# Performance work log

Hardware: AMD Instinct MI355X
Metric: run time of the kernel (lower is better)

Reference implementation:

```python
"""Hybrid decoder layer with parallel head groups (Hymba-style integration).

Inputs:
  x            (BATCH, SEQ, D_MODEL) float32 residual stream
  attn_norm    (DEPTH, D_MODEL)            RMSNorm gain before the mixer
  w_in         (DEPTH, D_MODEL, 3*MIX_WIDTH) single combined q/k/v projection for all head groups
  lambda_q1/k1/q2/k2 (DEPTH, HEAD_DIM)     differential-attention lambda re-parameterisation
  diff_subln   (DEPTH, 2*HEAD_DIM)         headwise RMSNorm gain of differential heads
  sb_subln     (DEPTH, HEAD_DIM)           headwise RMSNorm gain of stick-breaking heads
  w_out        (DEPTH, MIX_WIDTH, D_MODEL) single output projection over concatenated heads
  mlp_norm     (DEPTH, D_MODEL)            RMSNorm gain before the MLP
  w_up         (DEPTH, D_MODEL, D_FF)      squared-ReLU MLP up projection
  w_down       (DEPTH, D_FF, D_MODEL)      MLP down projection
  final_norm   (D_MODEL,)                  final RMSNorm gain
Output: (BATCH, SEQ, D_MODEL)
"""
import math
import jax, jax.numpy as jnp
from jax import lax
import numpy as np

D_MODEL = 1024
BATCH = 16
SEQ = 2048
DEPTH = 1

HEAD_DIM = 64
DIFF_WIDTH = D_MODEL // 2
N_DIFF_HEADS = DIFF_WIDTH // (2 * HEAD_DIM)
SB_WIDTH = D_MODEL - DIFF_WIDTH
N_SB_HEADS = SB_WIDTH // HEAD_DIM
MIX_WIDTH = DIFF_WIDTH + SB_WIDTH
D_FF = 4 * D_MODEL
Q_BLOCK = 128
EPS = 1e-6
LAMBDA_STD = 0.1


def rmsnorm(x, gain):
    xf = x.astype(jnp.float32)
    inv = lax.rsqrt(jnp.mean(xf * xf, axis=-1, keepdims=True) + EPS)
    return (xf * inv * gain.astype(jnp.float32)).astype(x.dtype)


def lambda_init_fn(layer_idx):
    return 0.8 - 0.6 * math.exp(-0.3 * layer_idx)


def alibi_slopes(n_heads):
    return jnp.asarray([2.0 ** (-8.0 * (h + 1) / n_heads) for h in range(n_heads)], dtype=jnp.float32)


def diff_attn_block(q1, q2, k1, k2, v, lam, slopes, q0):
    tq, tk = q1.shape[2], k1.shape[2]
    qpos = q0 + jnp.arange(tq)
    kpos = jnp.arange(tk)
    dist = (qpos[:, None] - kpos[None, :]).astype(jnp.float32)
    causal = dist >= 0
    bias = -slopes[:, None, None] * dist
    scale = 1.0 / math.sqrt(HEAD_DIM)

    def probs(q, k):
        s = jnp.einsum('bhqd,bhkd->bhqk', q, k).astype(jnp.float32) * scale + bias
        s = jnp.where(causal, s, -jnp.inf)
        return jax.nn.softmax(s, axis=-1)

    a = probs(q1, k1) - lam * probs(q2, k2)
    return jnp.einsum('bhqk,bhkd->bhqd', a.astype(v.dtype), v)


def stick_breaking_block(q, k, v, q0):
    tq, tk = q.shape[2], k.shape[2]
    qpos = q0 + jnp.arange(tq)
    kpos = jnp.arange(tk)
    strict = kpos[None, :] < qpos[:, None]
    z = jnp.einsum('bhqd,bhkd->bhqk', q, k).astype(jnp.float32) * (1.0 / math.sqrt(HEAD_DIM))
    log_beta = jax.nn.log_sigmoid(z)
    log_om = jnp.where(strict, jax.nn.log_sigmoid(-z), 0.0)
    later = lax.cumsum(log_om, axis=3, reverse=True) - log_om
    w = jnp.where(strict, jnp.exp(log_beta + later), 0.0)
    return jnp.einsum('bhqk,bhkd->bhqd', w.astype(v.dtype), v)


def to_heads(t, n_heads, dim):
    b, s, _ = t.shape
    return t.reshape(b, s, n_heads, dim).transpose(0, 2, 1, 3)


def hybrid_mixer(h, w_in, lq1, lk1, lq2, lk2, diff_g, sb_g, w_out, layer_idx):
    b, s, _ = h.shape
    proj = jnp.einsum('bsd,de->bse', h, w_in)
    dq, dk, dv, sq, sk, sv = jnp.split(
        proj, np.cumsum([DIFF_WIDTH, DIFF_WIDTH, DIFF_WIDTH, SB_WIDTH, SB_WIDTH])[:].tolist(), axis=-1)
    dq = to_heads(dq, 2 * N_DIFF_HEADS, HEAD_DIM)
    dk = to_heads(dk, 2 * N_DIFF_HEADS, HEAD_DIM)
    q1, q2 = dq[:, 0::2], dq[:, 1::2]
    k1, k2 = dk[:, 0::2], dk[:, 1::2]
    dv = to_heads(dv, N_DIFF_HEADS, 2 * HEAD_DIM)
    sq = to_heads(sq, N_SB_HEADS, HEAD_DIM)
    sk = to_heads(sk, N_SB_HEADS, HEAD_DIM)
    sv = to_heads(sv, N_SB_HEADS, HEAD_DIM)

    lam_init = lambda_init_fn(layer_idx)
    lam = (jnp.exp(jnp.sum(lq1.astype(jnp.float32) * lk1.astype(jnp.float32)))
           - jnp.exp(jnp.sum(lq2.astype(jnp.float32) * lk2.astype(jnp.float32)))
           + lam_init)
    slopes = alibi_slopes(N_DIFF_HEADS)

    diff_out, sb_out = [], []
    for i in range(s // Q_BLOCK):
        q0 = i * Q_BLOCK
        qe = q0 + Q_BLOCK
        diff_out.append(diff_attn_block(q1[:, :, q0:qe], q2[:, :, q0:qe], k1[:, :, :qe], k2[:, :, :qe],
                                        dv[:, :, :qe], lam, slopes, q0))
        sb_out.append(stick_breaking_block(sq[:, :, q0:qe], sk[:, :, :qe], sv[:, :, :qe], q0))
    diff_o = jnp.concatenate(diff_out, axis=2)
    sb_o = jnp.concatenate(sb_out, axis=2)

    diff_o = rmsnorm(diff_o, diff_g) * (1.0 - lam_init)
    sb_o = rmsnorm(sb_o, sb_g)
    diff_o = diff_o.transpose(0, 2, 1, 3).reshape(b, s, DIFF_WIDTH)
    sb_o = sb_o.transpose(0, 2, 1, 3).reshape(b, s, SB_WIDTH)
    mixed = jnp.concatenate([diff_o, sb_o], axis=-1)
    return jnp.einsum('bse,ed->bsd', mixed, w_out)


def setup_inputs(seed: int = 0) -> dict:
    key = jax.random.key(seed)
    ks = jax.random.split(key, 14)
    f32 = jnp.float32
    n = jax.random.normal
    return {
        "x": n(ks[0], (BATCH, SEQ, D_MODEL), f32),
        "attn_norm": 1.0 + 0.02 * n(ks[1], (DEPTH, D_MODEL), f32),
        "w_in": n(ks[2], (DEPTH, D_MODEL, 3 * MIX_WIDTH), f32) * D_MODEL ** -0.5,
        "lambda_q1": LAMBDA_STD * n(ks[3], (DEPTH, HEAD_DIM), f32),
        "lambda_k1": LAMBDA_STD * n(ks[4], (DEPTH, HEAD_DIM), f32),
        "lambda_q2": LAMBDA_STD * n(ks[5], (DEPTH, HEAD_DIM), f32),
        "lambda_k2": LAMBDA_STD * n(ks[6], (DEPTH, HEAD_DIM), f32),
        "diff_subln": 1.0 + 0.02 * n(ks[7], (DEPTH, 2 * HEAD_DIM), f32),
        "sb_subln": 1.0 + 0.02 * n(ks[8], (DEPTH, HEAD_DIM), f32),
        "w_out": n(ks[9], (DEPTH, MIX_WIDTH, D_MODEL), f32) * MIX_WIDTH ** -0.5,
        "mlp_norm": 1.0 + 0.02 * n(ks[10], (DEPTH, D_MODEL), f32),
        "w_up": n(ks[11], (DEPTH, D_MODEL, D_FF), f32) * D_MODEL ** -0.5,
        "w_down": n(ks[12], (DEPTH, D_FF, D_MODEL), f32) * D_FF ** -0.5,
        "final_norm": 1.0 + 0.02 * n(ks[13], (D_MODEL,), f32),
    }


def reference(x, attn_norm, w_in, lambda_q1, lambda_k1, lambda_q2, lambda_k2, diff_subln, sb_subln,
              w_out, mlp_norm, w_up, w_down, final_norm):
    h = x
    for l in range(DEPTH):
        a = rmsnorm(h, attn_norm[l])
        h = h + hybrid_mixer(a, w_in[l], lambda_q1[l], lambda_k1[l], lambda_q2[l], lambda_k2[l],
                             diff_subln[l], sb_subln[l], w_out[l], l)
        m = rmsnorm(h, mlp_norm[l])
        u = jnp.square(jax.nn.relu(jnp.einsum('bsd,df->bsf', m, w_up[l])))
        h = h + jnp.einsum('bsf,fd->bsd', u, w_down[l])
    return rmsnorm(h, final_norm)
```

## Files before the change

### kernel.hip

```cpp
#include <hip/hip_runtime.h>
#include <hip/hip_cooperative_groups.h>
#include <cstdio>
#include <cstdint>
namespace cg = cooperative_groups;
namespace pg8 {
#define PG8_LAS __attribute__((address_space(3)))
typedef unsigned short bf16_t;
typedef short bf16x8 __attribute__((ext_vector_type(8)));
typedef float f32x4 __attribute__((ext_vector_type(4)));
typedef unsigned u32x4 __attribute__((ext_vector_type(4)));
constexpr int BM = 256, BK = 64, HALF = 128, HTB = HALF * BK * 2  , STAGE_BYTES = 8 * HTB, NXCD = 8, WGM = 8;

__host__ __device__ __forceinline__ int lds_byte(int r, int c) { const int st = (r >> 4) * 2 + (c >> 5), rr = r & 15, cc = c & 31, ob = rr * 64 + cc * 2; return st * 1024 + (ob ^ (((ob >> 9) & 1) << 5)); }
__host__ __device__ __forceinline__ void stage_rc(int b, int& R, int& C) { const int st = b / 1024, sb = b % 1024, swz = sb ^ (((sb >> 9) & 1) << 5); R = (st >> 1) * 16 + swz / 64; C = (st & 1) * 32 + (swz % 64) / 2; }
__host__ __device__ __forceinline__ int perm32(int rho) { const int n = rho >> 4, i = rho & 15; return 8 * (i >> 2) + 4 * n + (i & 3); }

struct Unit { int pm, pn; };
struct Gemm { const bf16_t* A; const bf16_t* Bt; int M, N, K; };

struct StaticOrder {
    int nM, nN, nwg, G, c;
    __host__ __device__ void init(int M, int N, int G_, int c_) { nM = M / BM; nN = N / BM; nwg = nM * nN; G = G_; c = c_; }
    __host__ __device__ bool next(int i, Unit& u) const {
        const long L = (long)i * G + c; if (L >= nwg) return false;
        int wgid = (int)L; { const int q = nwg / NXCD, r = nwg % NXCD, xcd = wgid % NXCD, off = wgid / NXCD; wgid = (xcd < r ? xcd * (q + 1) : r * (q + 1) + (xcd - r) * q) + off; }
        const int nig = WGM * nN, gid = wgid / nig, fm = gid * WGM, gsz = (nM - fm) < WGM ? (nM - fm) : WGM;
        u.pm = fm + ((wgid % nig) % gsz); u.pn = (wgid % nig) / gsz; return true;
    }
    __device__ __forceinline__ void a_ready(const Unit&) const {}
    __device__ __forceinline__ void done(const Unit&) const {}
};

__device__ __forceinline__ unsigned cvt_pk_bf16(float lo, float hi) { unsigned r; asm volatile("v_cvt_pk_bf16_f32 %0, %1, %2" : "=v"(r) : "v"(lo), "v"(hi)); return r; }
typedef unsigned u32x2 __attribute__((ext_vector_type(2)));
struct EpiBf16Plain {
    static constexpr bool PERM = true, AFTER_DRAIN = false;
    bf16_t* O; int ldc;
    __device__ __forceinline__ void operator()(const f32x4 (&acc)[2][2][4][2], const Unit& u, int wr, int wc, int fr, int fq) const {
        const int row0 = u.pm * BM + wr * 64 + fr; const int col0 = u.pn * BM + wc * 32 + 8 * fq;
#pragma unroll
        for (int ai = 0; ai < 2; ++ai)
#pragma unroll
            for (int m = 0; m < 4; ++m) { bf16_t* rowp = O + (size_t)(row0 + ai * HALF + m * 16) * ldc + col0;
#pragma unroll
                for (int bj = 0; bj < 2; ++bj) { const f32x4 v0 = acc[ai][bj][m][0], v1 = acc[ai][bj][m][1];
                    u32x4 w; w.x = cvt_pk_bf16(v0[0], v0[1]); w.y = cvt_pk_bf16(v0[2], v0[3]); w.z = cvt_pk_bf16(v1[0], v1[1]); w.w = cvt_pk_bf16(v1[2], v1[3]);
                    *(u32x4*)(rowp + bj * HALF) = w; } }
    }
};
struct EpiSqRelu {
    static constexpr bool PERM = true, AFTER_DRAIN = false;
    bf16_t* O; int ldc; const float* ss;
    __device__ __forceinline__ void operator()(const f32x4 (&acc)[2][2][4][2], const Unit& u, int wr, int wc, int fr, int fq) const {
        const int row0 = u.pm * BM + wr * 64 + fr; const int col0 = u.pn * BM + wc * 32 + 8 * fq;
#pragma unroll
        for (int ai = 0; ai < 2; ++ai)
#pragma unroll
            for (int m = 0; m < 4; ++m) { const int row = row0 + ai * HALF + m * 16; bf16_t* rowp = O + (size_t)row * ldc + col0;
                const float sv = __hip_atomic_load(ss + row, __ATOMIC_RELAXED, __HIP_MEMORY_SCOPE_AGENT);
                const float inv = rsqrtf(sv * (1.0f / 1024.0f) + 1e-6f), inv2 = inv * inv;
#pragma unroll
                for (int bj = 0; bj < 2; ++bj) { f32x4 v0 = acc[ai][bj][m][0], v1 = acc[ai][bj][m][1];
#pragma unroll
                    for (int e = 0; e < 4; ++e) { const float a = fmaxf(v0[e], 0.f), b = fmaxf(v1[e], 0.f); v0[e] = a * a * inv2; v1[e] = b * b * inv2; }
                    u32x4 w; w.x = cvt_pk_bf16(v0[0], v0[1]); w.y = cvt_pk_bf16(v0[2], v0[3]); w.z = cvt_pk_bf16(v1[0], v1[1]); w.w = cvt_pk_bf16(v1[2], v1[3]);
                    *(u32x4*)(rowp + bj * HALF) = w; } }
    }
};
struct EpiResid {
    static constexpr bool PERM = false, AFTER_DRAIN = false;
    const float* base; float* out; bf16_t* ob; float* ss; int ldc;
    __device__ __forceinline__ void operator()(const f32x4 (&acc)[2][2][4][2], const Unit& u, int wr, int wc, int fr, int fq) const {
        const int col0 = u.pn * BM + wc * 32 + 4 * fq;
#pragma unroll
        for (int ai = 0; ai < 2; ++ai)
#pragma unroll
            for (int m = 0; m < 4; ++m) { const int r = u.pm * BM + ai * HALF + wr * 64 + m * 16 + fr; const size_t off = (size_t)r * ldc + col0; float s = 0.f;
#pragma unroll
                for (int bj = 0; bj < 2; ++bj)
#pragma unroll
                    for (int n = 0; n < 2; ++n) { const f32x4 bs = *(const f32x4*)(base + off + bj * HALF + n * 16); const f32x4 o = bs + acc[ai][bj][m][n];
                        *(f32x4*)(out + off + bj * HALF + n * 16) = o; s += (o[0] * o[0] + o[1] * o[1]) + (o[2] * o[2] + o[3] * o[3]);
                        if (ob) { u32x2 w; w.x = cvt_pk_bf16(o[0], o[1]); w.y = cvt_pk_bf16(o[2], o[3]); *(u32x2*)(ob + off + bj * HALF + n * 16) = w; } }
                s += __shfl_xor(s, 16); s += __shfl_xor(s, 32);
                if (fq == 0) (void)__hip_atomic_fetch_add(ss + r, s, __ATOMIC_RELAXED, __HIP_MEMORY_SCOPE_AGENT); }
    }
};

template <class Epi, class Sched, bool ALIGN_EPI = false, bool SP2 = false>
__device__ __forceinline__ void gemm_phase(PG8_LAS unsigned char* lds, const Gemm g, const Sched& S, const Epi& E) {
    const int tid = threadIdx.x, wid = __builtin_amdgcn_readfirstlane(tid >> 6), lane = tid & 63, wr = wid >> 2, wc = wid & 3, fr = lane & 15, fq = lane >> 4;
    const int K = g.K, nt = K / BK;
    unsigned voffA[2], voffB[2];
#pragma unroll
    for (int i = 0; i < 2; ++i) { int R, C; stage_rc(tid * 16 + i * 8192, R, C); const int Rb = Epi::PERM ? ((R & ~31) + perm32(R & 31)) : R;
        voffA[i] = (unsigned)(R * K + C) * 2u; voffB[i] = (unsigned)(Rb * K + C) * 2u; }
    const size_t kstep = (size_t)(BK * 2);
    const size_t hstep = (size_t)HALF * K * 2;
    const size_t tstep = 2 * hstep;
    const unsigned ldsw = (unsigned)wid * 1024u;
    const int aoff = lds_byte(wr * 64 + fr, fq * 8), boff = lds_byte(wc * 32 + fr, fq * 8);
#define PG8_SA(b, h) (((b) * 2 + (h)) * HTB)
#define PG8_SB(b, h) ((4 + (b) * 2 + (h)) * HTB)
#define PG8_STAGE(bufoff, gbase, voff) do { _Pragma("unroll") for (int _i = 0; _i < 2; ++_i) \
        __builtin_amdgcn_global_load_lds((const unsigned*)((const char*)(gbase) + (voff)[_i]), (PG8_LAS unsigned*)(lds + (bufoff) + ldsw + _i * 8192), 16, 0, 0); } while (0)
#define PG8_LDA(dst, b, h) do { _Pragma("unroll") for (int m = 0; m < 4; ++m) _Pragma("unroll") for (int k = 0; k < 2; ++k) dst[m][k] = *(const PG8_LAS bf16x8*)(lds + PG8_SA(b, h) + aoff + m * 2048 + k * 1024); } while (0)
#define PG8_LDB(dst, b, h) do { _Pragma("unroll") for (int n = 0; n < 2; ++n) _Pragma("unroll") for (int k = 0; k < 2; ++k) dst[n][k] = *(const PG8_LAS bf16x8*)(lds + PG8_SB(b, h) + boff + n * 2048 + k * 1024); } while (0)
#define PG8_MMA(ai, bj, At, Bt) do { __builtin_amdgcn_s_setprio(1); _Pragma("unroll") for (int m = 0; m < 4; ++m) _Pragma("unroll") for (int n = 0; n < 2; ++n) _Pragma("unroll") for (int k = 0; k < 2; ++k) \
        acc[ai][bj][m][n] = __builtin_amdgcn_mfma_f32_16x16x32_bf16(Bt[n][k], At[m][k], acc[ai][bj][m][n], 0, 0, 0); __builtin_amdgcn_s_setprio(0); } while (0)
#define PG8_WAIT_V(n) asm volatile("s_waitcnt vmcnt(" #n ")" ::: "memory")
#define PG8_WAIT_L(n) asm volatile("s_waitcnt lgkmcnt(" #n ")" ::: "memory")
#define PG8_BAR __builtin_amdgcn_s_barrier()
#define PG8_SCHED __builtin_amdgcn_sched_barrier(0)
    Unit cur, nxt; int ui = 0;
    if (!S.next(0, cur)) return;
    f32x4 acc[2][2][4][2];
#pragma unroll
    for (int a = 0; a < 2; ++a)
#pragma unroll
        for (int b = 0; b < 2; ++b)
#pragma unroll
            for (int m = 0; m < 4; ++m)
#pragma unroll
                for (int n = 0; n < 2; ++n) acc[a][b][m][n] = (f32x4){0.f, 0.f, 0.f, 0.f};
    bf16x8 At[4][2], B0[2][2], B1[2][2];
    const char* cA = (const char*)g.A + (size_t)cur.pm * tstep; const char* cB = (const char*)g.Bt + (size_t)cur.pn * tstep;
    S.a_ready(cur);
    if constexpr (SP2) {
        PG8_STAGE(PG8_SB(0, 0), cB, voffB); PG8_STAGE(PG8_SB(0, 1), cB + hstep, voffB); PG8_STAGE(PG8_SA(0, 0), cA, voffA); PG8_STAGE(PG8_SA(0, 1), cA + hstep, voffA);
        if (wr == 1) PG8_BAR;
        PG8_WAIT_V(2); PG8_BAR;
        PG8_STAGE(PG8_SB(1, 0), cB + kstep, voffB); PG8_STAGE(PG8_SA(1, 0), cA + kstep, voffA); PG8_STAGE(PG8_SB(1, 1), cB + hstep + kstep, voffB);
        PG8_WAIT_V(6); PG8_BAR;
    } else {
        PG8_STAGE(PG8_SB(0, 0), cB, voffB); PG8_STAGE(PG8_SA(0, 0), cA, voffA); PG8_STAGE(PG8_SB(0, 1), cB + hstep, voffB); PG8_STAGE(PG8_SA(0, 1), cA + hstep, voffA);
        if (wr == 1) PG8_BAR;
        PG8_WAIT_V(4); PG8_BAR;
        PG8_STAGE(PG8_SB(1, 0), cB + kstep, voffB); PG8_STAGE(PG8_SA(1, 0), cA + kstep, voffA); PG8_STAGE(PG8_SB(1, 1), cB + hstep + kstep, voffB);
        PG8_WAIT_V(6); PG8_BAR;
    }
    for (;;) {
        const bool has_next = S.next(ui + 1, nxt);
        const char* nA = has_next ? (const char*)g.A + (size_t)nxt.pm * tstep : cA; const char* nB = has_next ? (const char*)g.Bt + (size_t)nxt.pn * tstep : cB;
        for (int t = 0; t < nt; t += 2) {
            const bool last = (t == nt - 2);
            const char* a1 = cA + (size_t)(t + 1) * kstep;
            const char* a2 = last ? nA : cA + (size_t)(t + 2) * kstep; const char* b2 = last ? nB : cB + (size_t)(t + 2) * kstep;
            const char* a3 = a2 + kstep; const char* b3 = b2 + kstep;
            if (last && has_next) S.a_ready(nxt);
            if constexpr (SP2) {
            PG8_LDB(B0, 0, 0); PG8_LDB(B1, 0, 1); PG8_SCHED; PG8_LDA(At, 0, 0); PG8_STAGE(PG8_SA(1, 1), a1 + hstep, voffA);
            PG8_WAIT_V(8); PG8_WAIT_L(0); PG8_BAR; PG8_MMA(0, 0, At, B0); PG8_MMA(0, 1, At, B1); PG8_BAR; PG8_SCHED;
            PG8_LDA(At, 0, 1); PG8_STAGE(PG8_SB(0, 0), b2, voffB); PG8_STAGE(PG8_SB(0, 1), b2 + hstep, voffB); PG8_STAGE(PG8_SA(0, 0), a2, voffA);
            PG8_WAIT_V(8); PG8_WAIT_L(0); PG8_BAR; PG8_MMA(1, 0, At, B0); PG8_MMA(1, 1, At, B1); PG8_BAR; PG8_SCHED;
            PG8_LDB(B0, 1, 0); PG8_LDB(B1, 1, 1); PG8_SCHED; PG8_LDA(At, 1, 0); PG8_STAGE(PG8_SA(0, 1), a2 + hstep, voffA);
            PG8_WAIT_V(8); PG8_WAIT_L(0); PG8_BAR; PG8_MMA(0, 0, At, B0); PG8_MMA(0, 1, At, B1); PG8_BAR; PG8_SCHED;
            PG8_LDA(At, 1, 1); PG8_STAGE(PG8_SB(1, 0), b3, voffB); PG8_STAGE(PG8_SB(1, 1), b3 + hstep, voffB); PG8_STAGE(PG8_SA(1, 0), a3, voffA);
            PG8_WAIT_V(8); PG8_WAIT_L(0); PG8_BAR; PG8_MMA(1, 0, At, B0); PG8_MMA(1, 1, At, B1); PG8_BAR; PG8_SCHED;
            } else {
            PG8_LDB(B0, 0, 0); PG8_SCHED; PG8_LDA(At, 0, 0); PG8_STAGE(PG8_SA(1, 1), a1 + hstep, voffA);
            PG8_WAIT_L(8); PG8_BAR; PG8_WAIT_L(0); PG8_MMA(0, 0, At, B0); PG8_BAR; PG8_SCHED;
            PG8_LDB(B1, 0, 1); PG8_STAGE(PG8_SB(0, 0), b2, voffB);
            PG8_BAR; PG8_WAIT_L(0); PG8_MMA(0, 1, At, B1); PG8_BAR;
            PG8_LDA(At, 0, 1); PG8_STAGE(PG8_SA(0, 0), a2, voffA);
            PG8_BAR; PG8_WAIT_L(0); PG8_MMA(1, 0, At, B0); PG8_BAR; PG8_SCHED;
            PG8_STAGE(PG8_SB(0, 1), b2 + hstep, voffB);
            PG8_WAIT_V(6); PG8_BAR; PG8_MMA(1, 1, At, B1); PG8_BAR;
            PG8_LDB(B0, 1, 0); PG8_SCHED; PG8_LDA(At, 1, 0); PG8_STAGE(PG8_SA(0, 1), a2 + hstep, voffA);
            PG8_WAIT_L(8); PG8_BAR; PG8_WAIT_L(0); PG8_MMA(0, 0, At, B0); PG8_BAR; PG8_SCHED;
            PG8_LDB(B1, 1, 1); PG8_STAGE(PG8_SB(1, 0), b3, voffB);
            PG8_BAR; PG8_WAIT_L(0); PG8_MMA(0, 1, At, B1); PG8_BAR;
            PG8_LDA(At, 1, 1); PG8_STAGE(PG8_SA(1, 0), a3, voffA);
            PG8_BAR; PG8_WAIT_L(0); PG8_MMA(1, 0, At, B0); PG8_BAR; PG8_SCHED;
            PG8_STAGE(PG8_SB(1, 1), b3 + hstep, voffB);
            PG8_WAIT_V(6); PG8_BAR; PG8_MMA(1, 1, At, B1); PG8_BAR;
            }
        }
        if constexpr (ALIGN_EPI) { if (wr == 0) PG8_BAR; }
        if constexpr (!Epi::AFTER_DRAIN) { E(acc, cur, wr, wc, fr, fq); S.done(cur); }
        if (!has_next) break;
#pragma unroll
        for (int a = 0; a < 2; ++a)
#pragma unroll
            for (int b = 0; b < 2; ++b)
#pragma unroll
                for (int m = 0; m < 4; ++m)
#pragma unroll
                    for (int n = 0; n < 2; ++n) acc[a][b][m][n] = (f32x4){0.f, 0.f, 0.f, 0.f};
        cur = nxt; cA = nA; cB = nB; ++ui;
        if constexpr (ALIGN_EPI) { if (wr == 1) PG8_BAR; }
    }
    PG8_WAIT_V(0);
    if constexpr (!ALIGN_EPI) { if (wr == 0) PG8_BAR; }
    PG8_BAR;
    if constexpr (Epi::AFTER_DRAIN) { E.fused(acc, cur, wr, wc, fr, fq, lds, wid, lane); S.done(cur); }
#undef PG8_SA
#undef PG8_SB
#undef PG8_STAGE
#undef PG8_LDA
#undef PG8_LDB
#undef PG8_MMA
#undef PG8_WAIT_V
#undef PG8_WAIT_L
#undef PG8_BAR
#undef PG8_SCHED
}
}
#ifndef PG8_SP2
#define PG8_SP2 true
#endif
#ifndef PG8_ALIGN
#define PG8_ALIGN true
#endif
constexpr int NWAVES = 8;
constexpr int BATCH = 16, SEQ = 2048, D = 1024, FF = 4096, NPROJ = 3072;
constexpr int M = BATCH * SEQ;
constexpr float EPS = 1e-6f;
constexpr int C_DQ = 0, C_DK = 512, C_DV = 1024, C_SQ = 1536, C_SK = 2048, C_SV = 2560;
constexpr size_t MiB = 1u << 20;
constexpr size_t WS_CTL = 0, CTL_ZERO_BYTES = 1 * MiB;
constexpr size_t WS_SS1 = 0, WS_SS2 = 256 * 1024;
constexpr size_t WS_WQKV = 2 * MiB, WS_WO = 8 * MiB, WS_W1 = 10 * MiB, WS_W2 = 18 * MiB;
constexpr size_t WS_XN = 32 * MiB;
constexpr size_t WS_PROJ = 96 * MiB;
constexpr size_t WS_MIX = 288 * MiB;
constexpr size_t WS_U = 96 * MiB;
constexpr size_t WS_END = 352 * MiB;
constexpr int RING_OFF = 0, RING_BYTES = 131072;
constexpr int LDS_BYTES = 147456;

#define GAS __attribute__((address_space(1)))
#define LAS __attribute__((address_space(3)))
typedef unsigned short bf16;
typedef unsigned v4u __attribute__((ext_vector_type(4)));
typedef float f32x4 __attribute__((ext_vector_type(4)));
#define LDS_WAIT() asm volatile("s_waitcnt lgkmcnt(0)" ::: "memory")
__device__ __forceinline__ unsigned f2bf(float f) { unsigned u = __builtin_bit_cast(unsigned, f); return (u + 0x7fffu + ((u >> 16) & 1u)) >> 16; }
__device__ __forceinline__ unsigned pk2(float lo, float hi) { return f2bf(lo) | (f2bf(hi) << 16); }
__device__ __forceinline__ float bflo(unsigned w) { return __builtin_bit_cast(float, w << 16); }
__device__ __forceinline__ float bfhi(unsigned w) { return __builtin_bit_cast(float, w & 0xffff0000u); }

struct Frame {
    LAS unsigned char* lds;
    int tid, lane, wave, vcu, G;
};
__device__ __forceinline__ float wave_sum(float v) {
#pragma unroll
    for (int o = 1; o < 64; o <<= 1) v += __shfl_xor(v, o);
    return v;
}
__device__ __forceinline__ void p0_transpose_item(const float* W, int K, int N, bf16* WT, const float* ks, LAS float* scr, int item, int lane) {
    const int nblk = N / 32, kb = item / nblk, nb = item % nblk, k0 = 64 * kb, n0 = 32 * nb;
#pragma unroll 8
    for (int i = 0; i < 32; ++i) { const int kk = 2 * i + (lane >> 5); float v = W[(size_t)(k0 + kk) * N + n0 + (lane & 31)]; if (ks) v *= ks[k0 + kk]; scr[kk * 33 + (lane & 31)] = v; }
    LDS_WAIT(); asm volatile("" ::: "memory");
    const int c = lane & 7;
#pragma unroll
    for (int j = 0; j < 4; ++j) { const int n = (lane >> 3) + 8 * j; const LAS float* s = scr + (8 * c) * 33 + n;
        v4u o; o.x = pk2(s[0 * 33], s[1 * 33]); o.y = pk2(s[2 * 33], s[3 * 33]); o.z = pk2(s[4 * 33], s[5 * 33]); o.w = pk2(s[6 * 33], s[7 * 33]);
        *(GAS v4u*)(WT + (size_t)(n0 + n) * K + k0 + 8 * c) = o; }
    LDS_WAIT(); asm volatile("" ::: "memory");
}
__device__ __forceinline__ void rms_row_to_bf16(int lane, const float* xrow, const float* g, bf16* orow) {
    const GAS f32x4* xr = (const GAS f32x4*)xrow + lane; const GAS f32x4* gr = (const GAS f32x4*)g + lane;
    f32x4 v[4]; float s = 0.f;
#pragma unroll
    for (int j = 0; j < 4; ++j) { v[j] = xr[64 * j]; s += (v[j].x * v[j].x + v[j].y * v[j].y) + (v[j].z * v[j].z + v[j].w * v[j].w); }
    const float inv = rsqrtf(wave_sum(s) * (1.f / D) + EPS);
    GAS unsigned long long* o8 = (GAS unsigned long long*)orow + lane;
#pragma unroll
    for (int j = 0; j < 4; ++j) { const f32x4 gg = gr[64 * j];
        o8[64 * j] = (unsigned long long)pk2(v[j].x * inv * gg.x, v[j].y * inv * gg.y) | ((unsigned long long)pk2(v[j].z * inv * gg.z, v[j].w * inv * gg.w) << 32); }
}
struct Args { const float* in[14]; float* out; unsigned char* ws; int ph_lo, ph_hi, coop, pad; };

__device__ __forceinline__ void p0_prologue(Frame& F, const Args& a) {
    LAS float* scr = (LAS float*)(F.lds + RING_OFF + F.wave * 16384);
    const int gw = F.vcu * NWAVES + F.wave, NGW = F.G * NWAVES;
    unsigned char* ws = a.ws;
    constexpr int I_IN = (D / 64) * (NPROJ / 32), I_O = (D / 64) * (D / 32), I_1 = (D / 64) * (FF / 32), I_2 = (FF / 64) * (D / 32);
    constexpr int NITEMS = I_IN + I_O + I_1 + I_2;
    for (int it = gw; it < NITEMS; it += NGW) {
        int r = it;
        if (r < I_IN) { p0_transpose_item(a.in[2], D, NPROJ, (bf16*)(ws + WS_WQKV), nullptr, scr, r, F.lane); continue; } r -= I_IN;
        if (r < I_O) { p0_transpose_item(a.in[9], D, D, (bf16*)(ws + WS_WO), nullptr, scr, r, F.lane); continue; } r -= I_O;
        if (r < I_1) { p0_transpose_item(a.in[11], D, FF, (bf16*)(ws + WS_W1), a.in[10], scr, r, F.lane); continue; } r -= I_1;
        p0_transpose_item(a.in[12], FF, D, (bf16*)(ws + WS_W2), nullptr, scr, r, F.lane);
    }
    for (int m = gw; m < M; m += NGW) rms_row_to_bf16(F.lane, a.in[0] + (size_t)m * D, a.in[1], (bf16*)(ws + WS_XN) + (size_t)m * D);
}
__device__ __forceinline__ void p6_final(Frame& F, const Args& a, float* dst) {
    const int gw = F.vcu * NWAVES + F.wave, NGW = F.G * NWAVES;
    const float* ss2 = (const float*)(a.ws + WS_SS2); const GAS f32x4* gr = (const GAS f32x4*)a.in[13] + F.lane;
    f32x4 gg[4];
#pragma unroll
    for (int j = 0; j < 4; ++j) gg[j] = gr[64 * j];
    for (int m = gw; m < M; m += NGW) {
        const float inv = rsqrtf(__hip_atomic_load(ss2 + m, __ATOMIC_RELAXED, __HIP_MEMORY_SCOPE_AGENT) * (1.f / D) + EPS);
        const GAS f32x4* o = (const GAS f32x4*)(a.out + (size_t)m * D) + F.lane; GAS f32x4* w = (GAS f32x4*)(dst + (size_t)m * D) + F.lane;
#pragma unroll
        for (int j = 0; j < 4; ++j) { f32x4 v = o[64 * j]; v = v * inv * gg[j]; w[64 * j] = v; }
    }
}
typedef unsigned u32x4g __attribute__((ext_vector_type(4)));
__device__ __forceinline__ float lam_of(const float* lq1, const float* lk1, const float* lq2, const float* lk2) {
    float s1 = 0.f, s2 = 0.f;
    for (int i = 0; i < 64; ++i) { s1 += lq1[i] * lk1[i]; s2 += lq2[i] * lk2[i]; }
    return __expf(s1) - __expf(s2) + 0.2f;
}
namespace mixer {
typedef short bf16x8 __attribute__((ext_vector_type(8)));
typedef short s16x4 __attribute__((ext_vector_type(4)));
typedef short v4i16_t __attribute__((ext_vector_type(4)));
typedef float f32x16 __attribute__((ext_vector_type(16)));
typedef unsigned u32x4 __attribute__((ext_vector_type(4)));
typedef unsigned u32x2 __attribute__((ext_vector_type(2)));
typedef float f32x2_t __attribute__((ext_vector_type(2))); typedef __bf16 bf16x2_t __attribute__((ext_vector_type(2)));
constexpr int KSTR = 144, KBUF = 64 * KSTR;
constexpr int VSTRD = 320, VBUFD = 64 * VSTRD;
constexpr int VSTRS = 192, VBUFS = 64 * VSTRS;
constexpr int OFF_K = 0, OFF_V = 2 * KBUF, OFF_CNT = OFF_V + 2 * VBUFD, OFF_O1 = OFF_CNT + 128;
static_assert(OFF_O1 + 65536 <= RING_BYTES, "mixer LDS map");
constexpr float LOG2E = 1.4426950408889634f, LN2 = 0.6931471805599453f;
__device__ __forceinline__ s16x4 vtr(const LAS unsigned char* p) { return __builtin_bit_cast(s16x4, __builtin_amdgcn_ds_read_tr16_b64_v4i16((LAS v4i16_t*)p)); }
__device__ __forceinline__ unsigned cvtpk(float lo, float hi) { f32x2_t v = {lo, hi}; bf16x2_t b = __builtin_convertvector(v, bf16x2_t); return __builtin_bit_cast(unsigned, b); }
__device__ __forceinline__ float xhalf(float v) { return __shfl_xor(v, 32); }
#define CROW(r) (((r) & 3) + 8 * ((r) >> 2))
__device__ __forceinline__ void qk_tile(f32x16& p0, f32x16& p1, const LAS unsigned char* Kt, const bf16x8 (&qr)[4], int r32, int hi) {
    const LAS unsigned char* kb = Kt + r32 * KSTR + hi * 16;
#pragma unroll
    for (int r = 0; r < 16; ++r) { p0[r] = 0.f; p1[r] = 0.f; }
#pragma unroll
    for (int d0 = 0; d0 < 4; ++d0) {
        const bf16x8 a0 = *(const LAS bf16x8*)(kb + d0 * 32), a1 = *(const LAS bf16x8*)(kb + 32 * KSTR + d0 * 32);
        p0 = __builtin_amdgcn_mfma_f32_32x32x16_bf16(a0, qr[d0], p0, 0, 0, 0); p1 = __builtin_amdgcn_mfma_f32_32x32x16_bf16(a1, qr[d0], p1, 0, 0, 0); }
}
template <int NB, int VSTR> __device__ __forceinline__ void pv_tile(f32x16 (&o)[NB], const LAS unsigned char* vb, const f32x16& p0, const f32x16& p1) {
    u32x4 pw[4];
#pragma unroll
    for (int e = 0; e < 4; ++e) { pw[0][e] = cvtpk(p0[2 * e], p0[2 * e + 1]); pw[1][e] = cvtpk(p0[8 + 2 * e], p0[9 + 2 * e]); pw[2][e] = cvtpk(p1[2 * e], p1[2 * e + 1]); pw[3][e] = cvtpk(p1[8 + 2 * e], p1[9 + 2 * e]); }
#pragma unroll
    for (int ks = 0; ks < 4; ++ks)
#pragma unroll
        for (int nb = 0; nb < NB; ++nb) {
            const s16x4 lo = vtr(vb + (ks * 16) * VSTR + nb * 64), hh = vtr(vb + (ks * 16 + 8) * VSTR + nb * 64);
            const bf16x8 vf = {lo[0], lo[1], lo[2], lo[3], hh[0], hh[1], hh[2], hh[3]};
            o[nb] = __builtin_amdgcn_mfma_f32_32x32x16_bf16(vf, __builtin_bit_cast(bf16x8, pw[ks]), o[nb], 0, 0, 0); }
}
__device__ __forceinline__ void diff_unit(LAS unsigned char* lds, const bf16* proj, bf16* mixo, int b, int h, int qb, float lam, const float* g) {
    const int tid = threadIdx.x, lane = tid & 63, r32 = lane & 31, hi = lane >> 5, wid = __builtin_amdgcn_readfirstlane(tid >> 6);
    const size_t rowb = (size_t)b * SEQ; const int q0 = qb * 256, qw0 = q0 + wid * 32, qpos = qw0 + r32, NT = (q0 + 256) / 64;
    const float slope2 = exp2f(-2.f * (float)(h + 1)) * LOG2E, C2 = 0.125f * LOG2E;
    const int krow = tid >> 3, kch = tid & 7, vrow = tid >> 4, vch = tid & 15;
    const int vlane = (4 * (lane >> 5) + ((lane & 15) >> 2)) * VSTRD + (16 * ((lane >> 4) & 1) + 4 * (lane & 3)) * 2;
    LAS unsigned* o1s = (LAS unsigned*)(lds + OFF_O1) + wid * 2048 + lane;
    f32x16 o[4];
    for (int map = 0; map < 2; ++map) {
        const bf16* Qp = proj + (rowb + qpos) * NPROJ + C_DQ + h * 128 + map * 64;
        const bf16* Kb = proj + rowb * NPROJ + C_DK + h * 128 + map * 64 + (size_t)krow * NPROJ + kch * 8;
        const bf16* Vb = proj + rowb * NPROJ + C_DV + h * 128 + (size_t)vrow * NPROJ + vch * 8;
        bf16x8 qr[4];
#pragma unroll
        for (int d0 = 0; d0 < 4; ++d0) qr[d0] = *(const bf16x8*)(Qp + 16 * d0 + 8 * hi);
#pragma unroll
        for (int nb = 0; nb < 4; ++nb)
#pragma unroll
            for (int r = 0; r < 16; ++r) o[nb][r] = 0.f;
        float mref = -1e30f, l = 0.f;
        u32x4 kreg = *(const u32x4*)(Kb), vreg0 = *(const u32x4*)(Vb), vreg1 = *(const u32x4*)(Vb + (size_t)32 * NPROJ);
        __syncthreads();
        *(LAS u32x4*)(lds + OFF_K + krow * KSTR + kch * 16) = kreg; *(LAS u32x4*)(lds + OFF_V + vrow * VSTRD + vch * 16) = vreg0; *(LAS u32x4*)(lds + OFF_V + (vrow + 32) * VSTRD + vch * 16) = vreg1;
        __syncthreads();
        for (int t = 0; t < NT; ++t) {
            const int buf = t & 1;
            if (t + 1 < NT) { const size_t go = (size_t)(64 * (t + 1)) * NPROJ; kreg = *(const u32x4*)(Kb + go); vreg0 = *(const u32x4*)(Vb + go); vreg1 = *(const u32x4*)(Vb + go + (size_t)32 * NPROJ); }
            if (64 * t <= qw0) {
                f32x16 p0, p1;
                qk_tile(p0, p1, lds + OFF_K + buf * KBUF, qr, r32, hi);
                const int di = qpos - 64 * t - 4 * hi; const float bb = -slope2 * (float)di;
                const bool diag = (64 * t + 63 > qw0);
                float rm = -INFINITY;
#pragma unroll
                for (int r = 0; r < 16; ++r) {
                    p0[r] = __builtin_fmaf(p0[r], C2, __builtin_fmaf(slope2, (float)CROW(r), bb)); p1[r] = __builtin_fmaf(p1[r], C2, __builtin_fmaf(slope2, (float)(CROW(r) + 32), bb));
                    if (diag) { if (CROW(r) > di) p0[r] = -INFINITY; if (CROW(r) + 32 > di) p1[r] = -INFINITY; }
                    rm = fmaxf(rm, fmaxf(p0[r], p1[r])); }
                rm = fmaxf(rm, xhalf(rm));
                if (__any(rm > mref + 8.f)) {
                    const float mn = fmaxf(mref, rm), al = __builtin_amdgcn_exp2f(mref - mn); mref = mn; l *= al;
#pragma unroll
                    for (int nb = 0; nb < 4; ++nb)
#pragma unroll
                        for (int r = 0; r < 16; ++r) o[nb][r] *= al; }
                float ps = 0.f;
#pragma unroll
                for (int r = 0; r < 16; ++r) { p0[r] = __builtin_amdgcn_exp2f(p0[r] - mref); p1[r] = __builtin_amdgcn_exp2f(p1[r] - mref); ps += p0[r] + p1[r]; }
                l += ps;
                pv_tile<4, VSTRD>(o, lds + OFF_V + buf * VBUFD + vlane, p0, p1);
            }
            if (t + 1 < NT) { const int nb_ = buf ^ 1; *(LAS u32x4*)(lds + OFF_K + nb_ * KBUF + krow * KSTR + kch * 16) = kreg;
                *(LAS u32x4*)(lds + OFF_V + nb_ * VBUFD + vrow * VSTRD + vch * 16) = vreg0; *(LAS u32x4*)(lds + OFF_V + nb_ * VBUFD + (vrow + 32) * VSTRD + vch * 16) = vreg1; }
            __syncthreads();
        }
        const float lt = l + xhalf(l);
        if (map == 0) { const float rl = 1.f / lt;
#pragma unroll
            for (int nb = 0; nb < 4; ++nb)
#pragma unroll
                for (int k = 0; k < 8; ++k) o1s[(nb * 8 + k) * 64] = cvtpk(o[nb][2 * k] * rl, o[nb][2 * k + 1] * rl);
        } else { const float rl2 = lam / lt; float ssq = 0.f;
#pragma unroll
            for (int nb = 0; nb < 4; ++nb)
#pragma unroll
                for (int k = 0; k < 8; ++k) { const unsigned ow = o1s[(nb * 8 + k) * 64]; const float a = bflo(ow) - o[nb][2 * k] * rl2, c = bfhi(ow) - o[nb][2 * k + 1] * rl2; o[nb][2 * k] = a; o[nb][2 * k + 1] = c; ssq += a * a + c * c; }
            ssq += xhalf(ssq);
            const float inv = rsqrtf(ssq * (1.f / 128.f) + EPS) * 0.8f;
            bf16* orow = mixo + (rowb + qpos) * D + h * 128 + 4 * hi;
#pragma unroll
            for (int nb = 0; nb < 4; ++nb)
#pragma unroll
                for (int gq = 0; gq < 4; ++gq) { const int d = 32 * nb + 8 * gq; const f32x4 gv = *(const f32x4*)(g + d + 4 * hi);
                    u32x2 w; w.x = cvtpk(o[nb][4 * gq] * inv * gv[0], o[nb][4 * gq + 1] * inv * gv[1]); w.y = cvtpk(o[nb][4 * gq + 2] * inv * gv[2], o[nb][4 * gq + 3] * inv * gv[3]);
                    *(u32x2*)(orow + d) = w; }
        }
    }
}
__device__ __forceinline__ void sb_unit(LAS unsigned char* lds, const bf16* proj, bf16* mixo, int b, int h, int qb, const float* g) {
    const int tid = threadIdx.x, lane = tid & 63, r32 = lane & 31, hi = lane >> 5, wid = __builtin_amdgcn_readfirstlane(tid >> 6);
    const size_t rowb = (size_t)b * SEQ; const int q0 = qb * 256, qw0 = q0 + wid * 32, qpos = qw0 + r32, NT = (q0 + 256) / 64;
    const int krow = tid >> 3, kch = tid & 7;
    const int vlane = (4 * (lane >> 5) + ((lane & 15) >> 2)) * VSTRS + (16 * ((lane >> 4) & 1) + 4 * (lane & 3)) * 2;
    LAS int* cnt = (LAS int*)(lds + OFF_CNT);
    const bf16* Qp = proj + (rowb + qpos) * NPROJ + C_SQ + h * 64;
    const bf16* Kb = proj + rowb * NPROJ + C_SK + h * 64 + (size_t)krow * NPROJ + kch * 8;
    const bf16* Vb = proj + rowb * NPROJ + C_SV + h * 64 + (size_t)krow * NPROJ + kch * 8;
    bf16x8 qr[4];
#pragma unroll
    for (int d0 = 0; d0 < 4; ++d0) qr[d0] = *(const bf16x8*)(Qp + 16 * d0 + 8 * hi);
    f32x16 o[2];
#pragma unroll
    for (int nb = 0; nb < 2; ++nb)
#pragma unroll
        for (int r = 0; r < 16; ++r) o[nb][r] = 0.f;
    float R = 0.f; bool done = false;
    { const size_t go = (size_t)(64 * (NT - 1)) * NPROJ; u32x4 kreg = *(const u32x4*)(Kb + go), vreg = *(const u32x4*)(Vb + go);
      __syncthreads();
      if (tid < 32) cnt[tid] = 0;
      *(LAS u32x4*)(lds + OFF_K + krow * KSTR + kch * 16) = kreg; *(LAS u32x4*)(lds + OFF_V + krow * VSTRS + kch * 16) = vreg;
      __syncthreads(); }
    for (int it = 0; it < NT; ++it) {
        const int t = NT - 1 - it, buf = it & 1;
        u32x4 kreg, vreg;
        if (it + 1 < NT) { const size_t go = (size_t)(64 * (t - 1)) * NPROJ; kreg = *(const u32x4*)(Kb + go); vreg = *(const u32x4*)(Vb + go); }
        if (64 * t <= qw0 && !done) {
// ... 25 lines not shown
                    l0 += m0[r]; l1 += m1[r]; p0[r] = w0; p1[r] = w1; } }
            R += tot0 + tot1;
            pv_tile<2, VSTRS>(o, lds + OFF_V + buf * VBUFS + vlane, p0, p1);
            done = __all(R < -110.f);
        }
        if (done && lane == 0) (void)__hip_atomic_fetch_add(cnt + it, 1, __ATOMIC_RELAXED, __HIP_MEMORY_SCOPE_WORKGROUP);
        if (it + 1 < NT) { const int nb_ = buf ^ 1; *(LAS u32x4*)(lds + OFF_K + nb_ * KBUF + krow * KSTR + kch * 16) = kreg; *(LAS u32x4*)(lds + OFF_V + nb_ * VBUFS + krow * VSTRS + kch * 16) = vreg; }
        __syncthreads();
        if (__hip_atomic_load(cnt + it, __ATOMIC_RELAXED, __HIP_MEMORY_SCOPE_WORKGROUP) == 8) break;
    }
    float ssq = 0.f;
#pragma unroll
    for (int nb = 0; nb < 2; ++nb)
#pragma unroll
        for (int r = 0; r < 16; ++r) ssq += o[nb][r] * o[nb][r];
    ssq += xhalf(ssq);
    const float inv = rsqrtf(ssq * (1.f / 64.f) + EPS);
    bf16* orow = mixo + (rowb + qpos) * D + 512 + h * 64 + 4 * hi;
#pragma unroll
    for (int nb = 0; nb < 2; ++nb)
#pragma unroll
        for (int gq = 0; gq < 4; ++gq) { const int d = 32 * nb + 8 * gq; const f32x4 gv = *(const f32x4*)(g + d + 4 * hi);
            u32x2 w; w.x = cvtpk(o[nb][4 * gq] * inv * gv[0], o[nb][4 * gq + 1] * inv * gv[1]); w.y = cvtpk(o[nb][4 * gq + 2] * inv * gv[2], o[nb][4 * gq + 3] * inv * gv[3]);
            *(u32x2*)(orow + d) = w; }
}
#undef CROW
}
#ifndef REP0
#define REP0 1
#endif
#ifndef REP1
#define REP1 1
#endif
#ifndef REP2D
#define REP2D 1
#endif
#ifndef REP2S
#define REP2S 1
#endif
#ifndef REP3
#define REP3 1
#endif
#ifndef REP5
#define REP5 1
#endif
#ifndef REP6
#define REP6 1
#endif
#ifndef REP4
#define REP4 1
#endif
typedef GAS unsigned gu32;
constexpr size_t WS_BAR = 768 * 1024;
constexpr int MISC_OFF = RING_BYTES + 320;
#define XB_TMO      128
#define XB_XCNT(j)  (256  + 64 * (j))
#define XB_XSUB(j)  (1280 + 64 * (j))
#define XB_XGEN(j)  (2304 + 64 * (j))
#define XB_TOP      3328
#define XB_TOPGEN   3392
#define XCD_BAR_WORDS 3456
#define XB_SPIN_CAP (1u << 18)

__device__ __forceinline__ unsigned xb_ld(unsigned* p)              { return __hip_atomic_load(p, __ATOMIC_RELAXED, __HIP_MEMORY_SCOPE_AGENT); }
__device__ __forceinline__ unsigned xb_add(unsigned* p, unsigned v) { return __hip_atomic_fetch_add(p, v, __ATOMIC_RELAXED, __HIP_MEMORY_SCOPE_AGENT); }
__device__ __forceinline__ unsigned xb_xcc_id() { return (unsigned)__builtin_amdgcn_s_getreg((3 << 11) | 20) & 0xFu; }
#define XB_SPIN(cond, bar) do { unsigned _sp = 0; while (cond) { __builtin_amdgcn_s_sleep(1); \
    if ((++_sp & 255u) == 0u) { if (xb_ld(&(bar)[XB_TMO])) break; if (_sp > XB_SPIN_CAP) { atomicAdd(&(bar)[XB_TMO], 1u); break; } } } } while (0)

struct XcdBarrier {
    unsigned* bar; unsigned x;
    volatile LAS unsigned* st;
};

__device__ __forceinline__ XcdBarrier xcd_barrier_post(unsigned* bar, volatile LAS unsigned* st) {
    XcdBarrier b; b.bar = bar; b.x = xb_xcc_id(); b.st = st;
    if (threadIdx.x == 0) (void)xb_add(&bar[XB_XCNT(b.x)], 1u);
    return b;
}
__device__ __forceinline__ void xcd_barrier_complete(unsigned* bar, unsigned x, unsigned& nloc, unsigned& nx) {
    const unsigned G = gridDim.x * gridDim.y * gridDim.z;
    unsigned sum, cnt, mine, sp = 0u;
    for (;;) {
        sum = 0u; cnt = 0u; mine = 0u;
#pragma unroll
        for (unsigned j = 0; j < 16; ++j) { const unsigned c = xb_ld(&bar[XB_XCNT(j)]); sum += c; cnt += (c > 0u) ? 1u : 0u; mine = (j == x) ? c : mine; }
        if (sum == G) break;
        __builtin_amdgcn_s_sleep(1);
        if ((++sp & 255u) == 0u) { if (xb_ld(&bar[XB_TMO])) break; if (sp > XB_SPIN_CAP) { atomicAdd(&bar[XB_TMO], 1u); break; } }
    }
    nloc = mine > 0u ? mine : 1u; nx = cnt > 0u ? cnt : 1u;
}

__device__ __forceinline__ void xcd_barrier(const XcdBarrier& b) {
    asm volatile("s_waitcnt vmcnt(0)" ::: "memory");
    __syncthreads();
    if (threadIdx.x == 0) {
        unsigned* bar = b.bar;
        __builtin_amdgcn_s_waitcnt(0);
        unsigned nloc = b.st[0], nx = b.st[1];
        if (nloc == 0u) { xcd_barrier_complete(bar, b.x, nloc, nx); b.st[0] = nloc; b.st[1] = nx; }
        const unsigned old = xb_add(&bar[XB_XSUB(b.x)], 1u);
        const unsigned gen = old / nloc;
        if (old + 1u == (gen + 1u) * nloc) {
            __builtin_amdgcn_fence(__ATOMIC_RELEASE, "agent");
            asm volatile("s_waitcnt vmcnt(0)" ::: "memory");
            const unsigned og = xb_add(&bar[XB_TOP], 1u);
            const unsigned tg = og / nx;
            if (og + 1u == (tg + 1u) * nx) xb_add(&bar[XB_TOPGEN], 1u);
            else XB_SPIN(xb_ld(&bar[XB_TOPGEN]) == tg, bar);
            __builtin_amdgcn_fence(__ATOMIC_ACQUIRE, "agent");
            xb_add(&bar[XB_XGEN(b.x)], 1u);
            asm volatile("s_waitcnt vmcnt(0)" ::: "memory");
        } else {
            XB_SPIN(xb_ld(&bar[XB_XGEN(b.x)]) == gen, bar);
            __builtin_amdgcn_fence(__ATOMIC_ACQUIRE, "agent");
            asm volatile("s_waitcnt vmcnt(0)" ::: "memory");
        }
    }
    __syncthreads();
}

__global__ void __launch_bounds__(NWAVES * 64, 2) fwd(Args args) {
    extern __shared__ __attribute__((aligned(16))) unsigned char lds[];
    Frame F;
    F.lds = (LAS unsigned char*)lds;
    F.tid = threadIdx.x; F.lane = F.tid & 63; F.wave = __builtin_amdgcn_readfirstlane(F.tid >> 6);
    F.G = gridDim.x; { const int bx = blockIdx.x; F.vcu = (F.G % 8 == 0) ? (bx % 8) * (F.G / 8) + bx / 8 : bx; }
    unsigned char* ws = args.ws;
    const int lo = args.ph_lo, hi = args.ph_hi;
    for (int u = F.tid; u < (LDS_BYTES - RING_BYTES) / 4; u += NWAVES * 64) ((LAS unsigned*)(F.lds + RING_BYTES))[u] = 0u;
    __syncthreads();
    if (args.coop == 2) cg::this_grid().sync();
    XcdBarrier bar = xcd_barrier_post((unsigned*)(ws + WS_BAR), (volatile LAS unsigned*)(F.lds + MISC_OFF) + 8);
#define IN(k) (lo <= (k) && (k) < hi)
#define SEAM(k) do { if (IN(k) && IN((k) + 1)) { xcd_barrier(bar); } } while (0)
    if (IN(0)) { for (int rep = 0; rep < REP0; ++rep) p0_prologue(F, args); } SEAM(0);
    if (IN(1)) for (int rep = 0; rep < REP1; ++rep) {
        pg8::Gemm g{(const bf16*)(ws + WS_XN), (const bf16*)(ws + WS_WQKV), M, NPROJ, D}; pg8::StaticOrder S; S.init(M, NPROJ, F.G, (int)blockIdx.x);
        pg8::EpiBf16Plain E{(bf16*)(ws + WS_PROJ), NPROJ};
        pg8::gemm_phase<pg8::EpiBf16Plain, pg8::StaticOrder, PG8_ALIGN, PG8_SP2>(F.lds + RING_OFF, g, S, E);
    } SEAM(1);
    if (IN(2)) {
        const float lam = lam_of(args.in[3], args.in[4], args.in[5], args.in[6]);
        const bf16* proj = (const bf16*)(ws + WS_PROJ); bf16* mixo = (bf16*)(ws + WS_MIX);
        for (int pr_ = F.vcu; pr_ < BATCH * 4 * 4 * REP2D; pr_ += F.G) { const int pr = pr_ & (BATCH * 4 * 4 - 1), bh = pr >> 2, s = pr & 3;
            for (int k = 0; k < 2; ++k) mixer::diff_unit(F.lds, proj, mixo, bh >> 2, bh & 3, k ? s : 7 - s, lam, args.in[7]); }
        for (int u_ = F.vcu; u_ < BATCH * 8 * 8 * REP2S; u_ += F.G) { const int u = u_ & (BATCH * 8 * 8 - 1), bh = u >> 3, qb = (u + (u >> 8) * 3) & 7;
            mixer::sb_unit(F.lds, proj, mixo, bh >> 3, bh & 7, qb, args.in[8]); }
    }
    SEAM(2);
    if (IN(3) && REP3 > 1) {
        pg8::Gemm g{(const bf16*)(ws + WS_MIX), (const bf16*)(ws + WS_WO), M, D, D}; pg8::StaticOrder S; S.init(M, D, F.G, (int)blockIdx.x);
        pg8::EpiResid E{args.in[0], (float*)(ws + WS_PROJ), (bf16*)(ws + WS_PROJ + 128 * MiB), (float*)(ws + 512 * 1024), D};
        pg8::gemm_phase<pg8::EpiResid, pg8::StaticOrder, PG8_ALIGN, PG8_SP2>(F.lds + RING_OFF, g, S, E);
    }
    if (IN(3)) {
        pg8::Gemm g{(const bf16*)(ws + WS_MIX), (const bf16*)(ws + WS_WO), M, D, D}; pg8::StaticOrder S; S.init(M, D, F.G, (int)blockIdx.x);
        pg8::EpiResid E{args.in[0], args.out, (bf16*)(ws + WS_XN), (float*)(ws + WS_SS1), D};
        pg8::gemm_phase<pg8::EpiResid, pg8::StaticOrder, PG8_ALIGN, PG8_SP2>(F.lds + RING_OFF, g, S, E);
    } SEAM(3);
    if (IN(4)) for (int rep = 0; rep < REP4; ++rep) {
        pg8::Gemm g{(const bf16*)(ws + WS_XN), (const bf16*)(ws + WS_W1), M, FF, D}; pg8::StaticOrder S; S.init(M, FF, F.G, (int)blockIdx.x);
        pg8::EpiSqRelu E{(bf16*)(ws + WS_U), FF, (const float*)(ws + WS_SS1)};
        pg8::gemm_phase<pg8::EpiSqRelu, pg8::StaticOrder, PG8_ALIGN, PG8_SP2>(F.lds + RING_OFF, g, S, E);
    } SEAM(4);
    if (IN(5) && REP5 > 1) {
        pg8::Gemm g{(const bf16*)(ws + WS_U), (const bf16*)(ws + WS_W2), M, D, FF}; pg8::StaticOrder S; S.init(M, D, F.G, (int)blockIdx.x);
        pg8::EpiResid E{args.out, (float*)(ws + 352 * MiB), nullptr, (float*)(ws + 512 * 1024), D};
        pg8::gemm_phase<pg8::EpiResid, pg8::StaticOrder, PG8_ALIGN, PG8_SP2>(F.lds + RING_OFF, g, S, E);
    }
    if (IN(5)) {
        pg8::Gemm g{(const bf16*)(ws + WS_U), (const bf16*)(ws + WS_W2), M, D, FF}; pg8::StaticOrder S; S.init(M, D, F.G, (int)blockIdx.x);
        pg8::EpiResid E{args.out, args.out, nullptr, (float*)(ws + WS_SS2), D};
        pg8::gemm_phase<pg8::EpiResid, pg8::StaticOrder, PG8_ALIGN, PG8_SP2>(F.lds + RING_OFF, g, S, E);
    } SEAM(5);
    if (IN(6) && REP6 > 1) { p6_final(F, args, (float*)(ws + 352 * MiB)); }
    if (IN(6)) { p6_final(F, args, args.out); }
#undef IN
#undef SEAM
}

extern "C" void kernel_launch(void* const* d_in, const int* in_sizes, int n_in, void* d_out, int out_size, void* d_ws, size_t ws_size, hipStream_t stream) {
    static int grid = 0;
    if (grid == 0) {
        if (n_in != 14 || in_sizes[0] != M * D || out_size != M * D || ws_size < WS_END) { fprintf(stderr, "kernel_launch: unexpected shapes (n_in %d, in0 %d, out %d, ws %zu)\n", n_in, n_in > 0 ? in_sizes[0] : -1, out_size, ws_size); grid = -1; return; }
        int dev = 0, cus = 0;
        if (hipGetDevice(&dev) != hipSuccess || hipDeviceGetAttribute(&cus, hipDeviceAttributeMultiprocessorCount, dev) != hipSuccess) { grid = -1; return; }
        if (hipFuncSetAttribute((const void*)fwd, hipFuncAttributeMaxDynamicSharedMemorySize, LDS_BYTES) != hipSuccess) { fprintf(stderr, "kernel_launch: hipFuncSetAttribute failed\n"); grid = -1; return; }
        grid = cus;
    }
    if (grid < 0) return;
    (void)hipMemsetAsync((char*)d_ws + WS_CTL, 0, CTL_ZERO_BYTES, stream);
    Args a{};
    for (int i = 0; i < 14; ++i) a.in[i] = (const float*)d_in[i];
    a.out = (float*)d_out; a.ws = (unsigned char*)d_ws; a.coop = 0; a.pad = 0;
    unsigned char* ws = (unsigned char*)d_ws;
    a.ph_lo = 0; a.ph_hi = 7; a.coop = 1;
    void* kargs[] = {&a};
    hipError_t e = hipLaunchCooperativeKernel((const void*)fwd, dim3(grid), dim3(NWAVES * 64), kargs, LDS_BYTES, stream);
    if (e != hipSuccess) fprintf(stderr, "kernel_launch: cooperative launch failed: %s (grid %d)\n", hipGetErrorString(e), grid);
}
```

Before: 1.193 ms.

## Keep residual stream in bf16 workspace instead of fp32 output buffer

The residual stream after the attention and MLP output GEMMs is now stored only as bf16 in the workspace, read back as bf16 as the base for the second residual add and by the final RMSNorm. A new epilogue uses a permuted column layout so each lane handles 8 contiguous columns and can use 128-bit stores. This removes the fp32 residual writes and reads between phases and halves residual traffic. The cost is that the residual is rounded to bf16 before the MLP add and the final norm, which loses precision compared with keeping it in fp32.

```diff
diff --git a/kernel.hip b/kernel.hip
--- a/kernel.hip
+++ b/kernel.hip
@@ -84,6 +84,28 @@
                         if (ob) { u32x2 w; w.x = cvt_pk_bf16(o[0], o[1]); w.y = cvt_pk_bf16(o[2], o[3]); *(u32x2*)(ob + off + bj * HALF + n * 16) = w; } }
                 s += __shfl_xor(s, 16); s += __shfl_xor(s, 32);
                 if (fq == 0) (void)__hip_atomic_fetch_add(ss + r, s, __ATOMIC_RELAXED, __HIP_MEMORY_SCOPE_AGENT); }
+    }
+};
+template <bool BASE_F32> struct EpiResidB {
+    static constexpr bool PERM = true, AFTER_DRAIN = false;
+    const void* base; bf16_t* out; float* ss; int ldc;
+    __device__ __forceinline__ void operator()(const f32x4 (&acc)[2][2][4][2], const Unit& u, int wr, int wc, int fr, int fq) const {
+        const int row0 = u.pm * BM + wr * 64 + fr; const int col0 = u.pn * BM + wc * 32 + 8 * fq;
+#pragma unroll
+        for (int ai = 0; ai < 2; ++ai)
+#pragma unroll
+            for (int m = 0; m < 4; ++m) { const int row = row0 + ai * HALF + m * 16; const size_t off = (size_t)row * ldc + col0; float s = 0.f;
+#pragma unroll
+                for (int bj = 0; bj < 2; ++bj) { f32x4 v0 = acc[ai][bj][m][0], v1 = acc[ai][bj][m][1];
+                    if (BASE_F32) { const float* bp = (const float*)base + off + bj * HALF; v0 += *(const f32x4*)bp; v1 += *(const f32x4*)(bp + 4); }
+                    else { const u32x4 bw = *(const u32x4*)((const bf16_t*)base + off + bj * HALF);
+                        v0[0] += __builtin_bit_cast(float, bw.x << 16); v0[1] += __builtin_bit_cast(float, bw.x & 0xffff0000u); v0[2] += __builtin_bit_cast(float, bw.y << 16); v0[3] += __builtin_bit_cast(float, bw.y & 0xffff0000u);
+                        v1[0] += __builtin_bit_cast(float, bw.z << 16); v1[1] += __builtin_bit_cast(float, bw.z & 0xffff0000u); v1[2] += __builtin_bit_cast(float, bw.w << 16); v1[3] += __builtin_bit_cast(float, bw.w & 0xffff0000u); }
+                    s += ((v0[0] * v0[0] + v0[1] * v0[1]) + (v0[2] * v0[2] + v0[3] * v0[3])) + ((v1[0] * v1[0] + v1[1] * v1[1]) + (v1[2] * v1[2] + v1[3] * v1[3]));
+                    u32x4 w; w.x = cvt_pk_bf16(v0[0], v0[1]); w.y = cvt_pk_bf16(v0[2], v0[3]); w.z = cvt_pk_bf16(v1[0], v1[1]); w.w = cvt_pk_bf16(v1[2], v1[3]);
+                    *(u32x4*)(out + off + bj * HALF) = w; }
+                s += __shfl_xor(s, 16); s += __shfl_xor(s, 32);
+                if (fq == 0) (void)__hip_atomic_fetch_add(ss + row, s, __ATOMIC_RELAXED, __HIP_MEMORY_SCOPE_AGENT); }
     }
 };
 
@@ -291,15 +313,23 @@
 }
 __device__ __forceinline__ void p6_final(Frame& F, const Args& a, float* dst) {
     const int gw = F.vcu * NWAVES + F.wave, NGW = F.G * NWAVES;
-    const float* ss2 = (const float*)(a.ws + WS_SS2); const GAS f32x4* gr = (const GAS f32x4*)a.in[13] + F.lane;
+    const float* ss2 = (const float*)(a.ws + WS_SS2); const bf16* hb = (const bf16*)(a.ws + WS_XN);
     f32x4 gg[4];
 #pragma unroll
-    for (int j = 0; j < 4; ++j) gg[j] = gr[64 * j];
-    for (int m = gw; m < M; m += NGW) {
-        const float inv = rsqrtf(__hip_atomic_load(ss2 + m, __ATOMIC_RELAXED, __HIP_MEMORY_SCOPE_AGENT) * (1.f / D) + EPS);
-        const GAS f32x4* o = (const GAS f32x4*)(a.out + (size_t)m * D) + F.lane; GAS f32x4* w = (GAS f32x4*)(dst + (size_t)m * D) + F.lane;
-#pragma unroll
-        for (int j = 0; j < 4; ++j) { f32x4 v = o[64 * j]; v = v * inv * gg[j]; w[64 * j] = v; }
+    for (int j = 0; j < 2; ++j) { gg[2 * j] = *(const GAS f32x4*)(a.in[13] + 512 * j + 8 * F.lane); gg[2 * j + 1] = *(const GAS f32x4*)(a.in[13] + 512 * j + 8 * F.lane + 4); }
+    for (int m = gw; m < M; m += 2 * NGW) {
+        const int m2 = m + NGW;
+        v4u w[2][2];
+#pragma unroll
+        for (int j = 0; j < 2; ++j) { w[0][j] = *(const GAS v4u*)(hb + (size_t)m * D + 512 * j + 8 * F.lane); if (m2 < M) w[1][j] = *(const GAS v4u*)(hb + (size_t)m2 * D + 512 * j + 8 * F.lane); }
+#pragma unroll
+        for (int rr = 0; rr < 2; ++rr) { const int mm = rr ? m2 : m; if (mm >= M) break;
+            const float inv = rsqrtf(__hip_atomic_load(ss2 + mm, __ATOMIC_RELAXED, __HIP_MEMORY_SCOPE_AGENT) * (1.f / D) + EPS);
+#pragma unroll
+            for (int j = 0; j < 2; ++j) { const v4u x = w[rr][j];
+                f32x4 o0 = {bflo(x.x), bfhi(x.x), bflo(x.y), bfhi(x.y)}, o1 = {bflo(x.z), bfhi(x.z), bflo(x.w), bfhi(x.w)};
+                o0 = o0 * inv * gg[2 * j]; o1 = o1 * inv * gg[2 * j + 1];
+                GAS f32x4* op = (GAS f32x4*)(dst + (size_t)mm * D + 512 * j + 8 * F.lane); op[0] = o0; op[1] = o1; } }
     }
 }
 typedef unsigned u32x4g __attribute__((ext_vector_type(4)));
@@ -631,13 +661,13 @@
     SEAM(2);
     if (IN(3) && REP3 > 1) {
         pg8::Gemm g{(const bf16*)(ws + WS_MIX), (const bf16*)(ws + WS_WO), M, D, D}; pg8::StaticOrder S; S.init(M, D, F.G, (int)blockIdx.x);
-        pg8::EpiResid E{args.in[0], (float*)(ws + WS_PROJ), (bf16*)(ws + WS_PROJ + 128 * MiB), (float*)(ws + 512 * 1024), D};
-        pg8::gemm_phase<pg8::EpiResid, pg8::StaticOrder, PG8_ALIGN, PG8_SP2>(F.lds + RING_OFF, g, S, E);
+        pg8::EpiResidB<true> E{args.in[0], (bf16*)(ws + WS_PROJ), (float*)(ws + 512 * 1024), D};
+        pg8::gemm_phase<pg8::EpiResidB<true>, pg8::StaticOrder, PG8_ALIGN, PG8_SP2>(F.lds + RING_OFF, g, S, E);
     }
     if (IN(3)) {
         pg8::Gemm g{(const bf16*)(ws + WS_MIX), (const bf16*)(ws + WS_WO), M, D, D}; pg8::StaticOrder S; S.init(M, D, F.G, (int)blockIdx.x);
-        pg8::EpiResid E{args.in[0], args.out, (bf16*)(ws + WS_XN), (float*)(ws + WS_SS1), D};
-        pg8::gemm_phase<pg8::EpiResid, pg8::StaticOrder, PG8_ALIGN, PG8_SP2>(F.lds + RING_OFF, g, S, E);
+        pg8::EpiResidB<true> E{args.in[0], (bf16*)(ws + WS_XN), (float*)(ws + WS_SS1), D};
+        pg8::gemm_phase<pg8::EpiResidB<true>, pg8::StaticOrder, PG8_ALIGN, PG8_SP2>(F.lds + RING_OFF, g, S, E);
     } SEAM(3);
     if (IN(4)) for (int rep = 0; rep < REP4; ++rep) {
         pg8::Gemm g{(const bf16*)(ws + WS_XN), (const bf16*)(ws + WS_W1), M, FF, D}; pg8::StaticOrder S; S.init(M, FF, F.G, (int)blockIdx.x);
@@ -646,13 +676,13 @@
     } SEAM(4);
     if (IN(5) && REP5 > 1) {
         pg8::Gemm g{(const bf16*)(ws + WS_U), (const bf16*)(ws + WS_W2), M, D, FF}; pg8::StaticOrder S; S.init(M, D, F.G, (int)blockIdx.x);
-        pg8::EpiResid E{args.out, (float*)(ws + 352 * MiB), nullptr, (float*)(ws + 512 * 1024), D};
-        pg8::gemm_phase<pg8::EpiResid, pg8::StaticOrder, PG8_ALIGN, PG8_SP2>(F.lds + RING_OFF, g, S, E);
+        pg8::EpiResidB<false> E{(const bf16*)(ws + WS_XN), (bf16*)(ws + 352 * MiB), (float*)(ws + 512 * 1024), D};
+        pg8::gemm_phase<pg8::EpiResidB<false>, pg8::StaticOrder, PG8_ALIGN, PG8_SP2>(F.lds + RING_OFF, g, S, E);
     }
     if (IN(5)) {
         pg8::Gemm g{(const bf16*)(ws + WS_U), (const bf16*)(ws + WS_W2), M, D, FF}; pg8::StaticOrder S; S.init(M, D, F.G, (int)blockIdx.x);
-        pg8::EpiResid E{args.out, args.out, nullptr, (float*)(ws + WS_SS2), D};
-        pg8::gemm_phase<pg8::EpiResid, pg8::StaticOrder, PG8_ALIGN, PG8_SP2>(F.lds + RING_OFF, g, S, E);
+        pg8::EpiResidB<false> E{(const bf16*)(ws + WS_XN), (bf16*)(ws + WS_XN), (float*)(ws + WS_SS2), D};
+        pg8::gemm_phase<pg8::EpiResidB<false>, pg8::StaticOrder, PG8_ALIGN, PG8_SP2>(F.lds + RING_OFF, g, S, E);
     } SEAM(5);
     if (IN(6) && REP6 > 1) { p6_final(F, args, (float*)(ws + 352 * MiB)); }
     if (IN(6)) { p6_final(F, args, args.out); }
```

After: 1.133 ms. 5.0% less time.
